# Performance work log

Measured on AMD Instinct MI355X. Metric: run time of the kernel, lower is better.

The kernel has to match this reference:

```python
import math
import jax
import jax.numpy as jnp
from jax import lax

D_MODEL = 1024
BATCH = 8
SEQ = 2048
DEPTH = 4
DEC_BATCH = 32
DEC_SEQ = 32
PAST_LEN = 2048

CHUNK = 64
W_A = D_MODEL // 4
W_B = D_MODEL // 4
W_C = D_MODEL // 4
W_D = D_MODEL // 4
MIX_WIDTH = W_A + W_B + W_C + W_D
POOL_WINDOWS = (2, 4, 8, 16)
N_POOL = 4
POOL_GW = W_A // N_POOL
POOL_HIST = 15
H_B = 4
DH_B = W_B // H_B
BAND_CHUNKS = 8
ATTN_WINDOW = BAND_CHUNKS * CHUNK
REL_CLIP = 256
H_C = 4
DK_C = W_C // H_C
DV_C = W_C // H_C
CONV_W = 4
QKV_C = 3 * W_C
H_D = 4
DK_D = W_D // (2 * H_D)
DV_D = W_D // H_D
WK_D = H_D * DK_D
GLA_RANK = 16
GLA_GATE_NORM = 16.0
D_FF = 4 * D_MODEL
EPS = 1e-6
NEG_INF = -1e30
PROJ_SIZES = (W_A, 3 * W_B, QKV_C, W_C, H_C, H_C, WK_D, WK_D, W_D, W_D, GLA_RANK)
IN_COLS = W_A + 3 * W_B + QKV_C + W_C + 2 * H_C + 2 * WK_D + 2 * W_D + GLA_RANK


def _rmsnorm(x, g):
    xf = x.astype(jnp.float32)
    y = xf * lax.rsqrt(jnp.mean(xf * xf, axis=-1, keepdims=True) + EPS)
    return (y * g.astype(jnp.float32)).astype(x.dtype)


def _l2norm(x):
    return x * lax.rsqrt(jnp.sum(x * x, axis=-1, keepdims=True) + EPS)


def _split_cols(p):
    parts, off = [], 0
    for n in PROJ_SIZES:
        parts.append(p[..., off:off + n])
        off += n
    return parts


def _rel_bias(table, rel):
    idx = jnp.clip(rel, -REL_CLIP, REL_CLIP) + REL_CLIP
    return table.astype(jnp.float32)[:, idx]


def _to_chunks(t, cs):
    b, n = t.shape[0], t.shape[1] // cs
    t = t.reshape((b, n, cs) + t.shape[2:])
    return jnp.transpose(t, (1, 0, 3, 2) + tuple(range(4, t.ndim)))


def _from_chunks(t):
    n, b, h, cs = t.shape[:4]
    t = jnp.transpose(t, (1, 0, 3, 2) + tuple(range(4, t.ndim)))
    return t.reshape((b, n * cs, h) + t.shape[4:])


def _pool_mixer(u, hist, pos0, w_pool, scale):
    b, t = u.shape[:2]
    ext = jnp.concatenate([hist.astype(u.dtype), u], axis=1)
    ef = ext.astype(jnp.float32)
    c0 = jnp.concatenate([jnp.zeros((b, 1, W_A), jnp.float32), jnp.cumsum(ef, axis=1)], axis=1)
    pos = pos0 + jnp.arange(t)
    groups = []
    for gi, win in enumerate(POOL_WINDOWS):
        lo, hi = gi * POOL_GW, (gi + 1) * POOL_GW
        wsum = (c0[:, POOL_HIST + 1:POOL_HIST + 1 + t, lo:hi]
                - c0[:, POOL_HIST + 1 - win:POOL_HIST + 1 - win + t, lo:hi])
        cnt = jnp.minimum(win, pos + 1).astype(jnp.float32)[None, :, None]
        groups.append(wsum / cnt - ef[:, POOL_HIST:, lo:hi])
    pooled = jnp.stack(groups, axis=2)
    y = jnp.einsum('btgc,gcd->btgd', pooled, w_pool.astype(jnp.float32)).reshape(b, t, W_A)
    return (y * scale.astype(jnp.float32)).astype(u.dtype), ext[:, -POOL_HIST:]


def _band_attention_prompt(q, k, v, table):
    b, t = q.shape[:2]
    nc = t // CHUNK
    nb = BAND_CHUNKS + 1
    qc, kc, vc = (a.astype(jnp.float32).reshape(b, nc, CHUNK, H_B, DH_B) for a in (q, k, v))
    pad = ((0, 0), (BAND_CHUNKS, 0), (0, 0), (0, 0), (0, 0))
    kp, vp = jnp.pad(kc, pad), jnp.pad(vc, pad)
    kband = jnp.concatenate([kp[:, j:j + nc] for j in range(nb)], axis=2)
    vband = jnp.concatenate([vp[:, j:j + nc] for j in range(nb)], axis=2)
    qi = jnp.arange(CHUNK)
    kj = jnp.arange(nb * CHUNK)
    bias = _rel_bias(table, kj[None, :] - BAND_CHUNKS * CHUNK - qi[:, None])
    kpos = (jnp.arange(nc)[:, None] - BAND_CHUNKS) * CHUNK + kj[None, :]
    s = jnp.einsum('bnqhd,bnkhd->bnhqk', qc, kband) * (DH_B ** -0.5) + bias[None, None]
    s = jnp.where((kpos >= 0)[None, :, None, None, :], s, NEG_INF)
    p = jax.nn.softmax(s, axis=-1)
    o = jnp.einsum('bnhqk,bnkhd->bnqhd', p, vband)
    return o.reshape(b, t, W_B).astype(q.dtype)


def _attention_sample(q, k, v, k_cache, v_cache, table):
    b, t = q.shape[:2]
    n_cache = k_cache.shape[2]
    kall = jnp.concatenate([k_cache.astype(jnp.float32), jnp.transpose(k, (0, 2, 1, 3)).astype(jnp.float32)], axis=2)
    vall = jnp.concatenate([v_cache.astype(jnp.float32), jnp.transpose(v, (0, 2, 1, 3)).astype(jnp.float32)], axis=2)
    bias = _rel_bias(table, jnp.arange(n_cache + t)[None, :] - n_cache - jnp.arange(t)[:, None])
    s = jnp.einsum('bqhd,bhkd->bhqk', q.astype(jnp.float32), kall) * (DH_B ** -0.5) + bias[None]
    p = jax.nn.softmax(s, axis=-1)
    o = jnp.einsum('bhqk,bhkd->bqhd', p, vall)
    return o.reshape(b, t, W_B).astype(q.dtype)


def _gated_delta_chunked(q, k, v, g, beta, s0):
    t = q.shape[1]
    cs = min(CHUNK, t)
    xs = tuple(_to_chunks(a, cs) for a in (q, k, v, g, beta))
    incl = jnp.tril(jnp.ones((cs, cs), dtype=bool))
    strict = jnp.tril(jnp.ones((cs, cs), dtype=bool), -1)
    eye = jnp.eye(cs, dtype=jnp.float32)

    def step(S, inp):
        qc, kc, vc, gc, bc = inp
        dv = vc.shape[-1]
        G = jnp.cumsum(gc, axis=-1)
        diff = G[..., :, None] - G[..., None, :]
        dec = jnp.where(incl, jnp.exp(jnp.where(incl, diff, 0.0)), 0.0)
        A = jnp.where(strict, bc[..., :, None] * jnp.einsum('bhid,bhjd->bhij', kc, kc) * dec, 0.0)
        rhs = jnp.concatenate([bc[..., None] * vc, (bc * jnp.exp(G))[..., None] * kc], axis=-1)
        sol = lax.linalg.triangular_solve(A + eye, rhs, left_side=True, lower=True, unit_diagonal=True)
        u, w = sol[..., :dv], sol[..., dv:]
        un = u - jnp.einsum('bhik,bhkv->bhiv', w, S)
        qk = jnp.einsum('bhik,bhjk->bhij', qc, kc) * dec
        o = (jnp.einsum('bhik,bhkv->bhiv', qc * jnp.exp(G)[..., None], S)
             + jnp.einsum('bhij,bhjv->bhiv', qk, un))
        gl = G[..., -1:]
        S = (jnp.exp(gl)[..., None] * S
             + jnp.einsum('bhjk,bhjv->bhkv', kc * jnp.exp(gl - G)[..., None], un))
        return S, o

    s_fin, o = lax.scan(step, s0, xs)
    return _from_chunks(o), s_fin


def _gla_chunked(q, k, v, gk, s0):
    t = q.shape[1]
    cs = min(CHUNK, t)
    xs = tuple(_to_chunks(a, cs) for a in (q, k, v, gk))
    incl = jnp.tril(jnp.ones((cs, cs), dtype=bool))[:, :, None]

    def step(S, inp):
        qc, kc, vc, gc = inp
        G = jnp.cumsum(gc, axis=2)
        diff = G[:, :, :, None, :] - G[:, :, None, :, :]
        dec = jnp.where(incl, jnp.exp(jnp.where(incl, diff, 0.0)), 0.0)
        att = jnp.einsum('bhik,bhjk,bhijk->bhij', qc, kc, dec)
        o = (jnp.einsum('bhik,bhkv->bhiv', qc * jnp.exp(G), S)
             + jnp.einsum('bhij,bhjv->bhiv', att, vc))
        gl = G[:, :, -1:, :]
        S = (jnp.exp(gl[:, :, 0, :])[..., None] * S
             + jnp.einsum('bhjk,bhjv->bhkv', kc * jnp.exp(gl - G), vc))
        return S, o

    s_fin, o = lax.scan(step, s0, xs)
    return _from_chunks(o), s_fin


def _delta_mixer(qkv, z, a, bb, conv_hist, s0, conv_w, a_log, dt_bias, norm_g):
    b, t = qkv.shape[:2]
    ext = jnp.concatenate([conv_hist.astype(qkv.dtype), qkv], axis=1)
    acc = ext[:, 0:t] * conv_w[0]
    for j in range(1, CONV_W):
        acc = acc + ext[:, j:j + t] * conv_w[j]
    c = jax.nn.silu(acc.astype(jnp.float32))
    q = _l2norm(c[..., :W_C].reshape(b, t, H_C, DK_C)) * (DK_C ** -0.5)
    k = _l2norm(c[..., W_C:2 * W_C].reshape(b, t, H_C, DK_C))
    v = c[..., 2 * W_C:].reshape(b, t, H_C, DV_C)
    beta = jax.nn.sigmoid(bb.astype(jnp.float32))
    g = -jnp.exp(a_log.astype(jnp.float32)) * jax.nn.softplus(a.astype(jnp.float32) + dt_bias.astype(jnp.float32))
    o, s_new = _gated_delta_chunked(q, k, v, g, beta, s0.astype(jnp.float32))
    o = _rmsnorm(o, norm_g) * jax.nn.silu(z.astype(jnp.float32).reshape(b, t, H_C, DV_C))
    return o.reshape(b, t, W_C).astype(qkv.dtype), ext[:, -(CONV_W - 1):], s_new


def _gla_mixer(q, k, v, gate, gk_low, s0, w_gk, b_gk, norm_g):
    b, t = q.shape[:2]
    gk = jax.nn.log_sigmoid(jnp.einsum('btr,rk->btk', gk_low.astype(jnp.float32), w_gk.astype(jnp.float32))
                            + b_gk.astype(jnp.float32)) / GLA_GATE_NORM
    qh = q.astype(jnp.float32).reshape(b, t, H_D, DK_D) * (DK_D ** -0.5)
    kh = k.astype(jnp.float32).reshape(b, t, H_D, DK_D)
    vh = v.astype(jnp.float32).reshape(b, t, H_D, DV_D)
    o, s_new = _gla_chunked(qh, kh, vh, gk.reshape(b, t, H_D, DK_D), s0.astype(jnp.float32))
    o = _rmsnorm(o, norm_g) * jax.nn.silu(gate.astype(jnp.float32).reshape(b, t, H_D, DV_D))
    return o.reshape(b, t, W_D).astype(q.dtype), s_new


def _trunk(x, pos0, pool_h, kv_h, conv_h, sd_h, sg_h, w):
    (attn_norm_g, w_in, pool_w, pool_scale, rel_bias, conv_w, a_log, dt_bias, delta_norm_g,
     gla_w_gk, gla_b_gk, gla_norm_g, w_out, mlp_norm_g, w_up, w_down, final_norm_g) = w
    b, t = x.shape[:2]
    new_pool, new_k, new_v, new_conv, new_sd, new_sg = [], [], [], [], [], []
    for l in range(DEPTH):
        h = _rmsnorm(x, attn_norm_g[l])
        (u_a, qkv_b, qkv_c, z_c, a_c, b_c, q_d, k_d, v_d, g_d, gk_d) = _split_cols(
            jnp.einsum('btd,dc->btc', h, w_in[l]))
        y_a, st_pool = _pool_mixer(u_a, pool_h[l], pos0, pool_w[l], pool_scale[l])
        q_b, k_b, v_b = (qkv_b[..., i * W_B:(i + 1) * W_B].reshape(b, t, H_B, DH_B) for i in range(3))
        if kv_h is None:
            y_b = _band_attention_prompt(q_b, k_b, v_b, rel_bias[l])
            keep = min(ATTN_WINDOW, t)
            k_rows, v_rows = k_b[:, t - keep:], v_b[:, t - keep:]
        else:
            y_b = _attention_sample(q_b, k_b, v_b, kv_h[0][l], kv_h[1][l], rel_bias[l])
            k_rows, v_rows = k_b, v_b
        y_c, st_conv, st_d = _delta_mixer(qkv_c, z_c, a_c, b_c, conv_h[l], sd_h[l], conv_w[l],
                                          a_log[l], dt_bias[l], delta_norm_g[l])
        y_d, st_g = _gla_mixer(q_d, k_d, v_d, g_d, gk_d, sg_h[l], gla_w_gk[l], gla_b_gk[l], gla_norm_g[l])
        mix = jnp.concatenate([y_a, y_b, y_c, y_d], axis=-1)
        x = x + jnp.einsum('btc,cd->btd', mix, w_out[l])
        h2 = _rmsnorm(x, mlp_norm_g[l])
        up = jnp.square(jax.nn.relu(jnp.einsum('btd,df->btf', h2, w_up[l])))
        x = x + jnp.einsum('btf,fd->btd', up, w_down[l])
        new_pool.append(st_pool.astype(x.dtype))
        new_k.append(jnp.transpose(k_rows, (0, 2, 1, 3)))
        new_v.append(jnp.transpose(v_rows, (0, 2, 1, 3)))
        new_conv.append(st_conv.astype(x.dtype))
        new_sd.append(st_d.astype(x.dtype))
# ... rest of the reference not shown
```

## Files before the change

kernel.hip:

```cpp
#include <hip/hip_runtime.h>
#include <hip/hip_cooperative_groups.h>
#include <cstdio>
#include <cstdint>
namespace cg = cooperative_groups;

#ifndef ONE_LAUNCH
#define ONE_LAUNCH 1
#endif

typedef unsigned short bf16_t;
typedef short bf16x8 __attribute__((ext_vector_type(8)));
typedef float f32x4 __attribute__((ext_vector_type(4)));
typedef unsigned u32x4 __attribute__((ext_vector_type(4)));

constexpr int DM = 1024, NTOK = 17408, NPROMPT = 16384, PC = 3072, INC = 2840, DFF = 4096, DEPTH = 4;
constexpr int C_UA = 0, C_QB = 256, C_KB = 512, C_VB = 768, C_QC = 1024, C_ZC = 1792, C_AC = 2048, C_BC = 2052,
              C_QD = 2056, C_KD = 2184, C_VD = 2312, C_GD = 2568, C_GK = 2824;
constexpr int NITEM = 1152;
constexpr float EPSV = 1e-6f;
constexpr int HALF_LDS = 77824, LDS_BYTES = 2 * HALF_LDS;

constexpr size_t WB_IN = 0, WB_OUT = (size_t)PC * DM, WB_UP = WB_OUT + (size_t)DM * DM, WB_DN = WB_UP + (size_t)DFF * DM,
                 WB_ELEMS = WB_DN + (size_t)DM * DFF;
constexpr size_t OFF_WB0 = 0, OFF_WB1 = WB_ELEMS * 2, OFF_XRES = OFF_WB1 + WB_ELEMS * 2, OFF_XB = OFF_XRES + (size_t)NTOK * DM * 4,
// ... 54 lines not shown
    for (int k0 = 0; k0 < K; k0 += 16) {
        float a[4], b[4];
#pragma unroll
        for (int u = 0; u < 4; ++u) { a[u] = ldf(ap + (k0 + 4 * u) * a_cs); b[u] = ldf(bp + (k0 + 4 * u) * b_rs); }
#pragma unroll
        for (int u = 0; u < 4; ++u) acc = __builtin_amdgcn_mfma_f32_16x16x4f32(a[u], b[u], acc, 0, 0, 0);
    }
    return acc;
}

__device__ __forceinline__ int tid_opaque() { int t = threadIdx.x & 255; asm volatile("" : "+v"(t)); return t; }
__device__ __forceinline__ const float* xin_row(const Params& p, int row) {
    return row < NPROMPT ? p.x_prompt + (size_t)row * DM : p.x_sample + (size_t)(row - NPROMPT) * DM;
}

__device__ void convert_tile(const float* __restrict__ src, bf16_t* __restrict__ dst, int K, int N, const float* __restrict__ g, int tile, char* lds) {
    float* T = (float*)lds;
    const int nkt = K >> 6, kt = tile % nkt, nt = tile / nkt, t = tid_opaque();
    __syncthreads();
#pragma unroll
    for (int i = 0; i < 4; ++i) {
        const int kl = (t >> 4) + 16 * i, k = kt * 64 + kl, nl = (t & 15) * 4, n0 = nt * 64 + nl;
        float4 v = make_float4(0.f, 0.f, 0.f, 0.f);
        if (n0 < N) v = *(const float4*)(src + (size_t)k * N + n0);
        if (g) { const float s = g[k]; v.x *= s; v.y *= s; v.z *= s; v.w *= s; }
        T[(nl + 0) * 65 + kl] = v.x; T[(nl + 1) * 65 + kl] = v.y; T[(nl + 2) * 65 + kl] = v.z; T[(nl + 3) * 65 + kl] = v.w;
    }
    __syncthreads();
    const int n = t >> 2, kc = (t & 3) * 16;
    const float* r = T + n * 65 + kc;
    uint4 a, b;
    a.x = pack2(r[0], r[1]); a.y = pack2(r[2], r[3]); a.z = pack2(r[4], r[5]); a.w = pack2(r[6], r[7]);
    b.x = pack2(r[8], r[9]); b.y = pack2(r[10], r[11]); b.z = pack2(r[12], r[13]); b.w = pack2(r[14], r[15]);
    bf16_t* d = dst + (size_t)(nt * 64 + n) * K + kt * 64 + kc;
    *(uint4*)d = a; *(uint4*)(d + 8) = b;
}
constexpr int CV_IN = 16 * 48, CV_OUT = 16 * 16, CV_UP = 16 * 64, CV_DN = 64 * 16, CV_TOTAL = CV_IN + CV_OUT + CV_UP + CV_DN;
__device__ void convert_layer_item(const Params& p, int l, int it, char* lds) {
    bf16_t* wb = (bf16_t*)(p.ws + ((l & 1) ? OFF_WB1 : OFF_WB0));
    if (it < CV_IN) convert_tile(p.w_in + (size_t)l * DM * INC, wb + WB_IN, DM, INC, p.attn_norm_g + l * DM, it, lds);
    else if ((it -= CV_IN) < CV_OUT) convert_tile(p.w_out + (size_t)l * DM * DM, wb + WB_OUT, DM, DM, nullptr, it, lds);
    else if ((it -= CV_OUT) < CV_UP) convert_tile(p.w_up + (size_t)l * DM * DFF, wb + WB_UP, DM, DFF, p.mlp_norm_g + l * DM, it, lds);
    else { it -= CV_UP; convert_tile(p.w_down + (size_t)l * DFF * DM, wb + WB_DN, DFF, DM, nullptr, it, lds); }
}

__device__ void prologue_rows(const Params& p, int it) {
    const int w = tid_opaque() >> 6, lane = tid_opaque() & 63, row = it * 4 + w;
    const float* x = xin_row(p, row);
    float* xres = (float*)(p.ws + OFF_XRES) + (size_t)row * DM;
    bf16_t* xb = (bf16_t*)(p.ws + OFF_XB) + (size_t)row * DM;
    float* ssq = (float*)(p.ws + OFF_SSQ);
    float s = 0.f;
// ... 260 lines not shown
#pragma unroll
        for (int j = 0; j < 4; ++j) acc += bf2f(Raw[(tok + j) * 192 + ch]) * cw[j * 768 + cwi];
        const float cv = siluf(acc);
        if (which == 0) X[tok * 129 + 64 + d] = cv; else if (which == 1) Ks[tok * 65 + d] = cv; else X[tok * 129 + d] = cv;
    }
    __syncthreads();
    for (int tok = w; tok < cs; tok += 4) {
        const float kv = Ks[tok * 65 + lane], qv = X[tok * 129 + 64 + lane];
        const float sk = wave_sum(kv * kv), sq = wave_sum(qv * qv);
        Ks[tok * 65 + lane] = kv * rsqrtf(sk + EPSV);
        X[tok * 129 + 64 + lane] = qv * rsqrtf(sq + EPSV) * 0.125f;
    }
    if (t < cs) {
        const float a = bf2f(P[(size_t)(it.row0 + t) * PC + C_AC + h]), bb = bf2f(P[(size_t)(it.row0 + t) * PC + C_BC + h]);
        const float xs = a + p.dt_bias[l * 4 + h];
        const float sp = xs > 20.f ? xs : log1pf(expf(xs));
        Gs[t] = -expf(p.a_log[l * 4 + h]) * sp;
        Bs[t] = 1.f / (1.f + expf(-bb));
    }
    __syncthreads();
    if (w == 0) {
        float v = lane < cs ? Gs[lane] : 0.f;
#pragma unroll
        for (int o = 1; o < 64; o <<= 1) { const float n = __shfl_up(v, o); if (lane >= o) v += n; }
        if (lane < cs) Gs[lane] = v;
    }
    __syncthreads();
    const bool act = (w * 16 < cs);
    f32x4 qreg[4];
    if (act) {
        f32x4 aK[4], aQ[4];
// ... 105 lines not shown
    float* GL = (float*)(lds + 67072);
    float* WG = (float*)(lds + 71424);
    float* Tot = (float*)(lds + 73472);
    __syncthreads();
    for (int e = t; e < cs * 16; e += 256) GL[(e >> 4) * 17 + (e & 15)] = bf2f(P[(size_t)(it.row0 + (e >> 4)) * PC + C_GK + (e & 15)]);
    for (int e = t; e < 512; e += 256) WG[e] = p.gla_w_gk[(size_t)(l * 16 + (e >> 5)) * 128 + h * 32 + (e & 31)];
    __syncthreads();
    for (int e = t; e < cs * 32; e += 256) {
        const int tok = e >> 5, kk = e & 31;
        const bf16_t* pr = P + (size_t)(it.row0 + tok) * PC;
        Qg[tok * 33 + kk] = bf2f(pr[C_QD + h * 32 + kk]);
        Kn[tok * 33 + kk] = bf2f(pr[C_KD + h * 32 + kk]);
        float x = p.gla_b_gk[l * 128 + h * 32 + kk];
#pragma unroll
        for (int r = 0; r < 16; ++r) x += GL[tok * 17 + r] * WG[r * 32 + kk];
        const float ls = fminf(x, 0.f) - log1pf(expf(-fabsf(x)));
        Gs[tok * 33 + kk] = ls * (1.f / 16.f);
    }
    for (int e = t; e < cs * 64; e += 256) {
        const int tok = e >> 6, d = e & 63;
        Vs[tok * 65 + d] = bf2f(P[(size_t)(it.row0 + tok) * PC + C_VD + h * 64 + d]);
    }
    __syncthreads();
    {
        const int kk = t & 31, part = t >> 5, n = cs >> 3;
        float loc = 0.f;
        for (int i = 0; i < n; ++i) loc += Gs[(part * n + i) * 33 + kk];
        Tot[part * 32 + kk] = loc;
        __syncthreads();
        float base = 0.f;
        for (int pp = 0; pp < part; ++pp) base += Tot[pp * 32 + kk];
// ... 34 lines not shown
    if (act) {
        bf16_t* oO = (bf16_t*)(p.ws + OFF_REG + R_GO0) + (size_t)item * 4096;
#pragma unroll
        for (int vt = 0; vt < 4; ++vt) {
            f32x4 z = (f32x4){0.f, 0.f, 0.f, 0.f};
            f32x4 co = mm16(Att + w * 16 * 65, 65, 1, Vs + vt * 16, 65, 1, cs, z, lane);
#pragma unroll
            for (int r = 0; r < 4; ++r) oO[(w * 16 + fq * 4 + r) * 64 + vt * 16 + fr] = f2bf(co[r]);
        }
    }
}

__device__ void delta_scan(const Params& p, int l, int idx, char* lds) {
    const int t = tid_opaque(), lane = t & 63, w = t >> 6, fr = lane & 15, fq = lane >> 4;
    float* Sl = (float*)lds;
    int item0, nsteps, v0; float* outp; const float* s0 = nullptr;
    if (idx < 128) { const int bh = idx >> 2; v0 = (idx & 3) * 16; item0 = bh * 32; nsteps = 32; outp = p.out + O_DELTAP + ((size_t)l * 32 + bh) * 4096; }
    else { const int s = idx - 128, bh = s >> 2; v0 = (s & 3) * 16; item0 = 1024 + bh; nsteps = 1; outp = p.out + O_DELTAS + ((size_t)l * 128 + bh) * 4096;
           s0 = p.state_delta + ((size_t)l * 128 + bh) * 4096; }
    const float* gM = (const float*)(p.ws + OFF_REG + R_DM);
    const float* gN = (const float*)(p.ws + OFF_REG + R_DN);
    float* gS = (float*)(p.ws + OFF_REG + R_DS);
    f32x4 sreg;
#pragma unroll
    for (int r = 0; r < 4; ++r) sreg[r] = s0 ? s0[(w * 16 + fq * 4 + r) * 64 + v0 + fr] : 0.f;
    __syncthreads();
#pragma unroll
    for (int r = 0; r < 4; ++r) Sl[(w * 16 + fq * 4 + r) * 17 + fr] = sreg[r];
    __syncthreads();
    for (int c = 0; c < nsteps; ++c) {
        const size_t ib = (size_t)(item0 + c) * 4096;
        float aM[16];
#pragma unroll
        for (int kk = 0; kk < 16; ++kk) aM[kk] = gM[ib + (w * 16 + fr) * 64 + kk * 4 + fq];
        f32x4 acc;
#pragma unroll
        for (int r = 0; r < 4; ++r) { const int a = w * 16 + fq * 4 + r; acc[r] = gN[ib + a * 64 + v0 + fr]; gS[ib + a * 64 + v0 + fr] = sreg[r]; }
#pragma unroll
        for (int kk = 0; kk < 16; ++kk) acc = __builtin_amdgcn_mfma_f32_16x16x4f32(aM[kk], Sl[(kk * 4 + fq) * 17 + fr], acc, 0, 0, 0);
        __syncthreads();
        sreg = acc;
#pragma unroll
        for (int r = 0; r < 4; ++r) Sl[(w * 16 + fq * 4 + r) * 17 + fr] = sreg[r];
        __syncthreads();
    }
#pragma unroll
    for (int r = 0; r < 4; ++r) outp[(w * 16 + fq * 4 + r) * 64 + v0 + fr] = sreg[r];
}

__device__ void gla_scan(const Params& p, int l, int idx) {
    const int t = tid_opaque();
    int item0, nsteps, e; float* outp; float S = 0.f;
    if (idx < 256) { const int bh = idx >> 3; e = (idx & 7) * 256 + t; item0 = bh * 32; nsteps = 32; outp = p.out + O_GLAP + ((size_t)l * 32 + bh) * 2048; }
    else { const int s = idx - 256, bh = s >> 3; e = (s & 7) * 256 + t; item0 = 1024 + bh; nsteps = 1; outp = p.out + O_GLAS + ((size_t)l * 128 + bh) * 2048;
           S = p.state_gla[((size_t)l * 128 + bh) * 2048 + e]; }
    const float* gN = (const float*)(p.ws + OFF_REG + R_GN);
    const float* gD = (const float*)(p.ws + OFF_REG + R_GD);
    float* gS = (float*)(p.ws + OFF_REG + R_GS);
    const int a = e >> 6;
    for (int c = 0; c < nsteps; ++c) {
        const size_t ib = (size_t)(item0 + c);
        gS[ib * 2048 + e] = S;
        S = gD[ib * 32 + a] * S + gN[ib * 2048 + e];
    }
    outp[e] = S;
}

__device__ void attn_item(const Params& p, int l, int item, char* lds) {
    bf16_t* Ks = (bf16_t*)lds;
    bf16_t* Vt = (bf16_t*)(lds + 9216);
    float* bias = (float*)(lds + 18432);
    const bf16_t* P = (const bf16_t*)(p.ws + OFF_REG + R_P);
    bf16_t* mix = (bf16_t*)(p.ws + OFF_REG + R_MIX);
    const int t = tid_opaque(), lane = t & 63, w = t >> 6, fr = lane & 15, fq = lane >> 4;
    int b, h, c = 0, nq, qrow0, nkb, kb0 = 0; bool sample;
    if (item < 1024) { b = item >> 7; c = (item >> 2) & 31; h = item & 3; nq = 64; qrow0 = b * 2048 + c * 64; kb0 = c > 8 ? c - 8 : 0; nkb = c - kb0 + 1; sample = false; }
    else { const int s = item - 1024; b = s >> 2; h = s & 3; nq = 32; qrow0 = NPROMPT + b * 32; nkb = 9; sample = true; }
    __syncthreads();
    for (int i = t; i < 513; i += 256) bias[i] = p.rel_bias[(size_t)(l * 4 + h) * 513 + i];
    const bool act = (w * 16 < nq);
    bf16x8 qf0 = {0, 0, 0, 0, 0, 0, 0, 0}, qf1 = qf0;
    if (act) { const bf16_t* qp = P + (size_t)(qrow0 + w * 16 + fr) * PC + C_QB + h * 64 + fq * 8; qf0 = *(const bf16x8*)qp; qf1 = *(const bf16x8*)(qp + 32); }
    float m = -1e30f, lsum = 0.f;
    f32x4 o[4];
#pragma unroll
    for (int i = 0; i < 4; ++i) o[i] = (f32x4){0.f, 0.f, 0.f, 0.f};
    const int qi = w * 16 + fr;
    const int key = t >> 2, dc = (t & 3) * 16;
    for (int kb = 0; kb < nkb; ++kb) {
        int nvalid = 64, relbase;
        uint4 k0, k1, v0, v1;
        if (!sample) {
            relbase = (kb0 + kb - c) * 64;
            const bf16_t* kp = P + (size_t)(b * 2048 + (kb0 + kb) * 64 + key) * PC + C_KB + h * 64 + dc;
            k0 = *(const uint4*)kp; k1 = *(const uint4*)(kp + 8); v0 = *(const uint4*)(kp + 256); v1 = *(const uint4*)(kp + 264);
        } else if (kb < 8) {
            relbase = kb * 64 - 512;
            const size_t off = ((((size_t)l * 32 + b) * 4 + h) * 512 + kb * 64 + key) * 64 + dc;
            const float4* kp = (const float4*)(p.cache_k + off); const float4* vp = (const float4*)(p.cache_v + off);
            float4 a = kp[0], bb = kp[1], cc = kp[2], dd = kp[3];
            k0.x = pack2(a.x, a.y); k0.y = pack2(a.z, a.w); k0.z = pack2(bb.x, bb.y); k0.w = pack2(bb.z, bb.w);
            k1.x = pack2(cc.x, cc.y); k1.y = pack2(cc.z, cc.w); k1.z = pack2(dd.x, dd.y); k1.w = pack2(dd.z, dd.w);
            a = vp[0]; bb = vp[1]; cc = vp[2]; dd = vp[3];
            v0.x = pack2(a.x, a.y); v0.y = pack2(a.z, a.w); v0.z = pack2(bb.x, bb.y); v0.w = pack2(bb.z, bb.w);
            v1.x = pack2(cc.x, cc.y); v1.y = pack2(cc.z, cc.w); v1.z = pack2(dd.x, dd.y); v1.w = pack2(dd.z, dd.w);
        } else {
            relbase = 0; nvalid = 32;
            k0 = make_uint4(0, 0, 0, 0); k1 = k0; v0 = k0; v1 = k0;
            if (key < 32) {
                const bf16_t* kp = P + (size_t)(NPROMPT + b * 32 + key) * PC + C_KB + h * 64 + dc;
                k0 = *(const uint4*)kp; k1 = *(const uint4*)(kp + 8); v0 = *(const uint4*)(kp + 256); v1 = *(const uint4*)(kp + 264);
            }
        }
        __syncthreads();
        *(uint4*)(Ks + key * 72 + dc) = k0; *(uint4*)(Ks + key * 72 + dc + 8) = k1;
        {
            const unsigned vv[8] = {v0.x, v0.y, v0.z, v0.w, v1.x, v1.y, v1.z, v1.w};
#pragma unroll
            for (int j = 0; j < 8; ++j) { Vt[(dc + 2 * j) * 72 + key] = (bf16_t)(vv[j] & 0xffffu); Vt[(dc + 2 * j + 1) * 72 + key] = (bf16_t)(vv[j] >> 16); }
        }
        __syncthreads();
        if (act) {
            f32x4 s[4];
#pragma unroll
            for (int tt = 0; tt < 4; ++tt) {
                const bf16_t* kr = Ks + (tt * 16 + fr) * 72 + fq * 8;
                f32x4 z = (f32x4){0.f, 0.f, 0.f, 0.f};
                z = __builtin_amdgcn_mfma_f32_16x16x32_bf16(*(const bf16x8*)kr, qf0, z, 0, 0, 0);
                z = __builtin_amdgcn_mfma_f32_16x16x32_bf16(*(const bf16x8*)(kr + 32), qf1, z, 0, 0, 0);
                s[tt] = z;
            }
            float mb = -1e30f;
#pragma unroll
            for (int tt = 0; tt < 4; ++tt)
#pragma unroll
                for (int r = 0; r < 4; ++r) {
                    const int kj = tt * 16 + fq * 4 + r;
                    int rel = relbase + kj - qi; rel = rel < -256 ? -256 : (rel > 256 ? 256 : rel);
                    float sc = s[tt][r] * 0.125f + bias[rel + 256];
                    sc = (kj < nvalid) ? sc : -1e30f;
                    s[tt][r] = sc; mb = fmaxf(mb, sc);
                }
            mb = fmaxf(mb, __shfl_xor(mb, 16)); mb = fmaxf(mb, __shfl_xor(mb, 32));
            const float mn = fmaxf(m, mb), alpha = __expf(m - mn);
            m = mn;
            float ps = 0.f;
#pragma unroll
            for (int tt = 0; tt < 4; ++tt)
#pragma unroll
                for (int r = 0; r < 4; ++r) { const float pv = __expf(s[tt][r] - mn); s[tt][r] = pv; ps += pv; }
            lsum = lsum * alpha + ps;
#pragma unroll
            for (int dt = 0; dt < 4; ++dt) o[dt] *= alpha;
#pragma unroll
            for (int u = 0; u < 2; ++u) {
// ... 19 lines not shown
    }
}

__device__ void delta_out(const Params& p, int l, int item, char* lds) {
    const Item it = decode_item(item);
    const int cs = it.cs, h = it.h, t = tid_opaque(), lane = t & 63, w = t >> 6, fr = lane & 15, fq = lane >> 4;
    bf16_t* Rl = (bf16_t*)lds;
    float* Sl = (float*)(lds + 8448);
    const bf16_t* gR = (const bf16_t*)(p.ws + OFF_REG + R_DR) + (size_t)item * 4096;
    const bf16_t* gO = (const bf16_t*)(p.ws + OFF_REG + R_DO0) + (size_t)item * 4096;
    const float* gS = (const float*)(p.ws + OFF_REG + R_DS) + (size_t)item * 4096;
    const bf16_t* P = (const bf16_t*)(p.ws + OFF_REG + R_P);
    bf16_t* mix = (bf16_t*)(p.ws + OFF_REG + R_MIX);
    __syncthreads();
    for (int e = t; e < cs * 64; e += 256) Rl[(e >> 6) * 66 + (e & 63)] = gR[e];
    for (int e = t; e < 4096; e += 256) Sl[(e >> 6) * 65 + (e & 63)] = gS[e];
    __syncthreads();
    if (w * 16 < cs) {
        f32x4 acc[4]; float ss[4] = {0.f, 0.f, 0.f, 0.f};
#pragma unroll
        for (int vt = 0; vt < 4; ++vt) {
#pragma unroll
            for (int r = 0; r < 4; ++r) acc[vt][r] = bf2f(gO[(w * 16 + fq * 4 + r) * 64 + vt * 16 + fr]);
            acc[vt] = mm16(Rl + w * 16 * 66, 66, 1, Sl + vt * 16, 65, 1, 64, acc[vt], lane);
#pragma unroll
            for (int r = 0; r < 4; ++r) ss[r] += acc[vt][r] * acc[vt][r];
        }
#pragma unroll
        for (int r = 0; r < 4; ++r) {
            float s = ss[r];
            s += __shfl_xor(s, 1); s += __shfl_xor(s, 2); s += __shfl_xor(s, 4); s += __shfl_xor(s, 8);
            const float rs = rsqrtf(s * (1.f / 64.f) + EPSV);
// ... 7 lines not shown
        }
    }
}
__device__ void gla_out(const Params& p, int l, int item, char* lds) {
    const Item it = decode_item(item);
    const int cs = it.cs, h = it.h, t = tid_opaque(), lane = t & 63, w = t >> 6, fr = lane & 15, fq = lane >> 4;
    bf16_t* Ql = (bf16_t*)lds;
    float* Sl = (float*)(lds + 4352);
    const bf16_t* gQ = (const bf16_t*)(p.ws + OFF_REG + R_GQ) + (size_t)item * 2048;
    const bf16_t* gO = (const bf16_t*)(p.ws + OFF_REG + R_GO0) + (size_t)item * 4096;
    const float* gS = (const float*)(p.ws + OFF_REG + R_GS) + (size_t)item * 2048;
    const bf16_t* P = (const bf16_t*)(p.ws + OFF_REG + R_P);
    bf16_t* mix = (bf16_t*)(p.ws + OFF_REG + R_MIX);
    __syncthreads();
    for (int e = t; e < cs * 32; e += 256) Ql[(e >> 5) * 34 + (e & 31)] = gQ[e];
    for (int e = t; e < 2048; e += 256) Sl[(e >> 6) * 65 + (e & 63)] = gS[e];
    __syncthreads();
    if (w * 16 < cs) {
        f32x4 acc[4]; float ss[4] = {0.f, 0.f, 0.f, 0.f};
#pragma unroll
        for (int vt = 0; vt < 4; ++vt) {
#pragma unroll
            for (int r = 0; r < 4; ++r) acc[vt][r] = bf2f(gO[(w * 16 + fq * 4 + r) * 64 + vt * 16 + fr]);
            acc[vt] = mm16(Ql + w * 16 * 34, 34, 1, Sl + vt * 16, 65, 1, 32, acc[vt], lane);
#pragma unroll
            for (int r = 0; r < 4; ++r) ss[r] += acc[vt][r] * acc[vt][r];
        }
#pragma unroll
        for (int r = 0; r < 4; ++r) {
            float s = ss[r];
            s += __shfl_xor(s, 1); s += __shfl_xor(s, 2); s += __shfl_xor(s, 4); s += __shfl_xor(s, 8);
            const float rs = rsqrtf(s * (1.f / 64.f) + EPSV);
            const int row = it.row0 + w * 16 + fq * 4 + r;
#pragma unroll
            for (int vt = 0; vt < 4; ++vt) {
                const int v = vt * 16 + fr;
                const float z = bf2f(P[(size_t)row * PC + C_GD + h * 64 + v]);
                mix[(size_t)row * DM + 768 + h * 64 + v] = f2bf(acc[vt][r] * rs * p.gla_norm_g[l * 64 + v] * siluf(z));
            }
        }
    }
}

__device__ void pool_item(const Params& p, int l, int item, char* lds) {
    const int tile = item >> 2, g = item & 3, win = 2 << g;
    const int t = tid_opaque(), lane = t & 63, w = t >> 6, fr = lane & 15, fq = lane >> 4;
    float* Wl = (float*)lds;
    float* U = (float*)(lds + 16640);
    float* Pl = (float*)(lds + 28672);
    const bf16_t* P = (const bf16_t*)(p.ws + OFF_REG + R_P);
    bf16_t* mix = (bf16_t*)(p.ws + OFF_REG + R_MIX);
    int b, t0, row0; bool sample;
    if (tile < 512) { b = tile >> 6; t0 = (tile & 63) * 32; row0 = b * 2048 + t0; sample = false; }
    else { b = tile - 512; t0 = 0; row0 = NPROMPT + b * 32; sample = true; }
    __syncthreads();
    for (int e = t; e < 4096; e += 256) Wl[(e >> 6) * 65 + (e & 63)] = p.pool_w[((size_t)(l * 4 + g) * 64) * 64 + e];
    for (int e = t; e < 47 * 64; e += 256) {
        const int r = e >> 6, ch = e & 63, tt = r - 15;
        float v;
        if (t0 + tt >= 0) v = bf2f(P[(size_t)(row0 + tt) * PC + C_UA + g * 64 + ch]);
        else v = sample ? p.cache_pool[((size_t)(l * 32 + b) * 15 + (15 + tt)) * 256 + g * 64 + ch] : 0.f;
        U[e] = v;
    }
    __syncthreads();
    for (int e = t; e < 32 * 64; e += 256) {
        const int tt = e >> 6, ch = e & 63;
        float s = 0.f;
        for (int j = 0; j < win; ++j) s += U[(15 + tt - j) * 64 + ch];
        const int pos1 = t0 + tt + 1;
        const float cnt = (sample || pos1 > win) ? (float)win : (float)pos1;
        Pl[tt * 65 + ch] = s / cnt - U[(15 + tt) * 64 + ch];
    }
    __syncthreads();
#pragma unroll
    for (int mt = 0; mt < 2; ++mt) {
        f32x4 z = (f32x4){0.f, 0.f, 0.f, 0.f};
        f32x4 y = mm16(Pl + mt * 16 * 65, 65, 1, Wl + w * 16, 65, 1, 64, z, lane);
        const int d = g * 64 + w * 16 + fr;
        const float sc = p.pool_scale[l * 256 + d];
#pragma unroll
        for (int r = 0; r < 4; ++r) mix[(size_t)(row0 + mt * 16 + fq * 4 + r) * DM + d] = f2bf(y[r] * sc);
    }
}

__device__ void copy_outs(const Params& p, int l) {
    const bf16_t* P = (const bf16_t*)(p.ws + OFF_REG + R_P);
    int t512 = threadIdx.x; asm volatile("" : "+v"(t512));
    const size_t gt = (size_t)blockIdx.x * 512 + t512, gs = (size_t)gridDim.x * 512;
    for (size_t e = gt; e < 2 * 1048576; e += gs) {
        const int kv = (int)(e >> 20), r = (int)(e & 1048575), d = r & 63, j = (r >> 6) & 511, h = (r >> 15) & 3, b = r >> 17;
        p.out[(kv ? O_VP : O_KP) + (size_t)l * 1048576 + r] = bf2f(P[(size_t)(b * 2048 + 1536 + j) * PC + (kv ? C_VB : C_KB) + h * 64 + d]);
    }
    for (size_t e = gt; e < 2 * 262144; e += gs) {
        const int kv = (int)(e >> 18), r = (int)(e & 262143), d = r & 63, j = (r >> 6) & 31, h = (r >> 11) & 3, b = r >> 13;
        p.out[(kv ? O_VS : O_KS) + (size_t)l * 262144 + r] = bf2f(P[(size_t)(NPROMPT + b * 32 + j) * PC + (kv ? C_VB : C_KB) + h * 64 + d]);
    }
    for (size_t e = gt; e < 40 * 3840; e += gs) {
// ... 42 lines not shown
        }
        return;
    }
    if (ph == 1 + 7 * DEPTH) { ITEMS(NTOK / 4) { final_rows(p, 2 * k_ + half); } return; }
    const int l = (ph - 1) / 7, sp = (ph - 1) % 7;
    const bf16_t* wb = (const bf16_t*)(p.ws + ((l & 1) ? OFF_WB1 : OFF_WB0));
    float* ssq = (float*)(p.ws + OFF_SSQ);
    bf16_t* xb = (bf16_t*)(p.ws + OFF_XB);
    float* xres = (float*)(p.ws + OFF_XRES);
    if (sp == 0) {
        EpiNorm<0> e; e.O = (bf16_t*)(p.ws + OFF_REG + R_P); e.ldc = PC; e.ssq = ssq;
        gemm_run(lds0, xb, wb + WB_IN, PC, DM, e);
    } else if (sp == 1) {
        ITEMS(2 * NITEM) { const int it = 2 * k_ + half; if (it < NITEM) delta_prep(p, l, it, lds); else gla_prep(p, l, it - NITEM, lds); }
    } else if (sp == 2) {
        ITEMS(128 + 256 + NITEM + 512 + 1024) {
            int i = 2 * k_ + half;
            if (i < 128) delta_scan(p, l, i, lds);
            else if ((i -= 128) < 256) gla_scan(p, l, i);
            else if ((i -= 256) < NITEM) attn_item(p, l, i, lds);
            else if ((i -= NITEM) < 512) delta_scan(p, l, 128 + i, lds);
            else gla_scan(p, l, 256 + (i - 512));
        }
    } else if (sp == 3) {
        const int ncv = (l + 1 < DEPTH) ? CV_TOTAL : 0;
        ITEMS(2 * NITEM + 2176 + ncv) {
            int i = 2 * k_ + half;
            if (i < NITEM) delta_out(p, l, i, lds);
            else if ((i -= NITEM) < NITEM) gla_out(p, l, i, lds);
            else if ((i -= NITEM) < 2176) pool_item(p, l, i, lds);
            else convert_layer_item(p, l + 1, i - 2176, lds);
        }
        copy_outs(p, l);
    } else if (sp == 4) {
        EpiRes e; e.xres = xres; e.xb = xb; e.ssq = ssq;
        gemm_run(lds0, (const bf16_t*)(p.ws + OFF_REG + R_MIX), wb + WB_OUT, DM, DM, e);
    } else if (sp == 5) {
        EpiNorm<1> e; e.O = (bf16_t*)(p.ws + OFF_REG); e.ldc = DFF; e.ssq = ssq;
        gemm_run(lds0, xb, wb + WB_UP, DFF, DM, e);
    } else {
        EpiRes e; e.xres = xres; e.xb = xb; e.ssq = ssq;
        gemm_run(lds0, (const bf16_t*)(p.ws + OFF_REG), wb + WB_DN, DM, DFF, e);
    }
}
#define XB_TMO      128
#define XB_XCNT(j)  (256  + 64 * (j))
// ... 107 lines not shown
```

Measured before the change: 4.717 ms.

## Batch weight-convert tiles, prefetch scans and attention KV, merge pool groups, fold sample states

Several independent changes land together. Weight conversion now handles four 64x64 tiles per item, with all loads issued before the LDS transpose. The delta and GLA scans drop the single-step sample path, and their sample state updates are moved into delta_out and gla_out. The delta scan double-buffers its state in LDS and prefetches the next chunk's operands, and attention prefetches the next KV block while computing the current one. Pooling now handles all four channel groups in one item with vectorised loads, and softplus/logsigmoid switch to fast intrinsics, which lowers accuracy slightly and uses more registers.

```diff
diff --git a/kernel.hip b/kernel.hip
--- a/kernel.hip
+++ b/kernel.hip
@@ -92,28 +92,42 @@
     return row < NPROMPT ? p.x_prompt + (size_t)row * DM : p.x_sample + (size_t)(row - NPROMPT) * DM;
 }
 
-__device__ void convert_tile(const float* __restrict__ src, bf16_t* __restrict__ dst, int K, int N, const float* __restrict__ g, int tile, char* lds) {
+__device__ void convert_tile(const float* __restrict__ src, bf16_t* __restrict__ dst, int K, int N, const float* __restrict__ g, int item, char* lds) {
     float* T = (float*)lds;
-    const int nkt = K >> 6, kt = tile % nkt, nt = tile / nkt, t = tid_opaque();
-    __syncthreads();
-#pragma unroll
-    for (int i = 0; i < 4; ++i) {
-        const int kl = (t >> 4) + 16 * i, k = kt * 64 + kl, nl = (t & 15) * 4, n0 = nt * 64 + nl;
-        float4 v = make_float4(0.f, 0.f, 0.f, 0.f);
-        if (n0 < N) v = *(const float4*)(src + (size_t)k * N + n0);
-        if (g) { const float s = g[k]; v.x *= s; v.y *= s; v.z *= s; v.w *= s; }
-        T[(nl + 0) * 65 + kl] = v.x; T[(nl + 1) * 65 + kl] = v.y; T[(nl + 2) * 65 + kl] = v.z; T[(nl + 3) * 65 + kl] = v.w;
-    }
+    const int nk4 = K >> 8, k4 = item % nk4, nt = item / nk4, t = tid_opaque();
+    const int nl = (t & 15) * 4, n0 = nt * 64 + nl;
+    float4 v[16];
+#pragma unroll
+    for (int q = 0; q < 4; ++q)
+#pragma unroll
+        for (int i = 0; i < 4; ++i) {
+            const int k = k4 * 256 + q * 64 + (t >> 4) + 16 * i;
+            float4 x = make_float4(0.f, 0.f, 0.f, 0.f);
+            if (n0 < N) x = *(const float4*)(src + (size_t)k * N + n0);
+            if (g) { const float sc = g[k]; x.x *= sc; x.y *= sc; x.z *= sc; x.w *= sc; }
+            v[q * 4 + i] = x;
+        }
+    __syncthreads();
+#pragma unroll
+    for (int q = 0; q < 4; ++q)
+#pragma unroll
+        for (int i = 0; i < 4; ++i) {
+            float* Tq = T + q * (64 * 65); const int kl = (t >> 4) + 16 * i; const float4 x = v[q * 4 + i];
+            Tq[(nl + 0) * 65 + kl] = x.x; Tq[(nl + 1) * 65 + kl] = x.y; Tq[(nl + 2) * 65 + kl] = x.z; Tq[(nl + 3) * 65 + kl] = x.w;
+        }
     __syncthreads();
     const int n = t >> 2, kc = (t & 3) * 16;
-    const float* r = T + n * 65 + kc;
-    uint4 a, b;
-    a.x = pack2(r[0], r[1]); a.y = pack2(r[2], r[3]); a.z = pack2(r[4], r[5]); a.w = pack2(r[6], r[7]);
-    b.x = pack2(r[8], r[9]); b.y = pack2(r[10], r[11]); b.z = pack2(r[12], r[13]); b.w = pack2(r[14], r[15]);
-    bf16_t* d = dst + (size_t)(nt * 64 + n) * K + kt * 64 + kc;
-    *(uint4*)d = a; *(uint4*)(d + 8) = b;
-}
-constexpr int CV_IN = 16 * 48, CV_OUT = 16 * 16, CV_UP = 16 * 64, CV_DN = 64 * 16, CV_TOTAL = CV_IN + CV_OUT + CV_UP + CV_DN;
+#pragma unroll
+    for (int q = 0; q < 4; ++q) {
+        const float* r = T + q * (64 * 65) + n * 65 + kc;
+        u32x4 a, b;
+        a[0] = pack2(r[0], r[1]); a[1] = pack2(r[2], r[3]); a[2] = pack2(r[4], r[5]); a[3] = pack2(r[6], r[7]);
+        b[0] = pack2(r[8], r[9]); b[1] = pack2(r[10], r[11]); b[2] = pack2(r[12], r[13]); b[3] = pack2(r[14], r[15]);
+        bf16_t* d = dst + (size_t)(nt * 64 + n) * K + k4 * 256 + q * 64 + kc;
+        *(u32x4*)d = a; *(u32x4*)(d + 8) = b;
+    }
+}
+constexpr int CV_IN = 4 * 48, CV_OUT = 4 * 16, CV_UP = 4 * 64, CV_DN = 16 * 16, CV_TOTAL = CV_IN + CV_OUT + CV_UP + CV_DN;
 __device__ void convert_layer_item(const Params& p, int l, int it, char* lds) {
     bf16_t* wb = (bf16_t*)(p.ws + ((l & 1) ? OFF_WB1 : OFF_WB0));
     if (it < CV_IN) convert_tile(p.w_in + (size_t)l * DM * INC, wb + WB_IN, DM, INC, p.attn_norm_g + l * DM, it, lds);
@@ -404,7 +418,7 @@
     if (t < cs) {
         const float a = bf2f(P[(size_t)(it.row0 + t) * PC + C_AC + h]), bb = bf2f(P[(size_t)(it.row0 + t) * PC + C_BC + h]);
         const float xs = a + p.dt_bias[l * 4 + h];
-        const float sp = xs > 20.f ? xs : log1pf(expf(xs));
+        const float sp = fmaxf(xs, 0.f) + __logf(1.f + __expf(-fabsf(xs)));
         Gs[t] = -expf(p.a_log[l * 4 + h]) * sp;
         Bs[t] = 1.f / (1.f + expf(-bb));
     }
@@ -540,7 +554,7 @@
         float x = p.gla_b_gk[l * 128 + h * 32 + kk];
 #pragma unroll
         for (int r = 0; r < 16; ++r) x += GL[tok * 17 + r] * WG[r * 32 + kk];
-        const float ls = fminf(x, 0.f) - log1pf(expf(-fabsf(x)));
+        const float ls = fminf(x, 0.f) - __logf(1.f + __expf(-fabsf(x)));
         Gs[tok * 33 + kk] = ls * (1.f / 16.f);
     }
     for (int e = t; e < cs * 64; e += 256) {
@@ -605,34 +619,37 @@
 __device__ void delta_scan(const Params& p, int l, int idx, char* lds) {
     const int t = tid_opaque(), lane = t & 63, w = t >> 6, fr = lane & 15, fq = lane >> 4;
     float* Sl = (float*)lds;
-    int item0, nsteps, v0; float* outp; const float* s0 = nullptr;
-    if (idx < 128) { const int bh = idx >> 2; v0 = (idx & 3) * 16; item0 = bh * 32; nsteps = 32; outp = p.out + O_DELTAP + ((size_t)l * 32 + bh) * 4096; }
-    else { const int s = idx - 128, bh = s >> 2; v0 = (s & 3) * 16; item0 = 1024 + bh; nsteps = 1; outp = p.out + O_DELTAS + ((size_t)l * 128 + bh) * 4096;
-           s0 = p.state_delta + ((size_t)l * 128 + bh) * 4096; }
-    const float* gM = (const float*)(p.ws + OFF_REG + R_DM);
-    const float* gN = (const float*)(p.ws + OFF_REG + R_DN);
-    float* gS = (float*)(p.ws + OFF_REG + R_DS);
-    f32x4 sreg;
-#pragma unroll
-    for (int r = 0; r < 4; ++r) sreg[r] = s0 ? s0[(w * 16 + fq * 4 + r) * 64 + v0 + fr] : 0.f;
-    __syncthreads();
-#pragma unroll
-    for (int r = 0; r < 4; ++r) Sl[(w * 16 + fq * 4 + r) * 17 + fr] = sreg[r];
-    __syncthreads();
-    for (int c = 0; c < nsteps; ++c) {
-        const size_t ib = (size_t)(item0 + c) * 4096;
-        float aM[16];
-#pragma unroll
-        for (int kk = 0; kk < 16; ++kk) aM[kk] = gM[ib + (w * 16 + fr) * 64 + kk * 4 + fq];
-        f32x4 acc;
-#pragma unroll
-        for (int r = 0; r < 4; ++r) { const int a = w * 16 + fq * 4 + r; acc[r] = gN[ib + a * 64 + v0 + fr]; gS[ib + a * 64 + v0 + fr] = sreg[r]; }
-#pragma unroll
-        for (int kk = 0; kk < 16; ++kk) acc = __builtin_amdgcn_mfma_f32_16x16x4f32(aM[kk], Sl[(kk * 4 + fq) * 17 + fr], acc, 0, 0, 0);
-        __syncthreads();
+    const int bh = idx >> 2, v0 = (idx & 3) * 16, item0 = bh * 32;
+    float* outp = p.out + O_DELTAP + ((size_t)l * 32 + bh) * 4096;
+    const float* gM = (const float*)(p.ws + OFF_REG + R_DM) + (size_t)item0 * 4096 + (w * 16 + fr) * 64 + fq;
+    const float* gN = (const float*)(p.ws + OFF_REG + R_DN) + (size_t)item0 * 4096 + (w * 16 + fq * 4) * 64 + v0 + fr;
+    float* gS = (float*)(p.ws + OFF_REG + R_DS) + (size_t)item0 * 4096 + (w * 16 + fq * 4) * 64 + v0 + fr;
+    f32x4 sreg = (f32x4){0.f, 0.f, 0.f, 0.f};
+    __syncthreads();
+#pragma unroll
+    for (int r = 0; r < 4; ++r) Sl[(w * 16 + fq * 4 + r) * 17 + fr] = 0.f;
+    float aMn[16]; f32x4 accn;
+#pragma unroll
+    for (int kk = 0; kk < 16; ++kk) aMn[kk] = gM[kk * 4];
+#pragma unroll
+    for (int r = 0; r < 4; ++r) accn[r] = gN[r * 64];
+    __syncthreads();
+    for (int c = 0; c < 32; ++c) {
+        float aM[16]; f32x4 acc = accn;
+#pragma unroll
+        for (int kk = 0; kk < 16; ++kk) aM[kk] = aMn[kk];
+        const size_t nb = (size_t)(c < 31 ? c + 1 : 31) * 4096;
+#pragma unroll
+        for (int kk = 0; kk < 16; ++kk) aMn[kk] = gM[nb + kk * 4];
+#pragma unroll
+        for (int r = 0; r < 4; ++r) { accn[r] = gN[nb + r * 64]; gS[(size_t)c * 4096 + r * 64] = sreg[r]; }
+        const float* Sc = Sl + (c & 1) * (64 * 17);
+        float* Sn = Sl + ((c + 1) & 1) * (64 * 17);
+#pragma unroll
+        for (int kk = 0; kk < 16; ++kk) acc = __builtin_amdgcn_mfma_f32_16x16x4f32(aM[kk], Sc[(kk * 4 + fq) * 17 + fr], acc, 0, 0, 0);
         sreg = acc;
 #pragma unroll
-        for (int r = 0; r < 4; ++r) Sl[(w * 16 + fq * 4 + r) * 17 + fr] = sreg[r];
+        for (int r = 0; r < 4; ++r) Sn[(w * 16 + fq * 4 + r) * 17 + fr] = sreg[r];
         __syncthreads();
     }
 #pragma unroll
@@ -641,19 +658,14 @@
 
 __device__ void gla_scan(const Params& p, int l, int idx) {
     const int t = tid_opaque();
-    int item0, nsteps, e; float* outp; float S = 0.f;
-    if (idx < 256) { const int bh = idx >> 3; e = (idx & 7) * 256 + t; item0 = bh * 32; nsteps = 32; outp = p.out + O_GLAP + ((size_t)l * 32 + bh) * 2048; }
-    else { const int s = idx - 256, bh = s >> 3; e = (s & 7) * 256 + t; item0 = 1024 + bh; nsteps = 1; outp = p.out + O_GLAS + ((size_t)l * 128 + bh) * 2048;
-           S = p.state_gla[((size_t)l * 128 + bh) * 2048 + e]; }
-    const float* gN = (const float*)(p.ws + OFF_REG + R_GN);
-    const float* gD = (const float*)(p.ws + OFF_REG + R_GD);
-    float* gS = (float*)(p.ws + OFF_REG + R_GS);
-    const int a = e >> 6;
-    for (int c = 0; c < nsteps; ++c) {
-        const size_t ib = (size_t)(item0 + c);
-        gS[ib * 2048 + e] = S;
-        S = gD[ib * 32 + a] * S + gN[ib * 2048 + e];
-    }
+    const int bh = idx >> 3, e = (idx & 7) * 256 + t, item0 = bh * 32, a = e >> 6;
+    float* outp = p.out + O_GLAP + ((size_t)l * 32 + bh) * 2048;
+    const float* gN = (const float*)(p.ws + OFF_REG + R_GN) + (size_t)item0 * 2048 + e;
+    const float* gD = (const float*)(p.ws + OFF_REG + R_GD) + (size_t)item0 * 32 + a;
+    float* gS = (float*)(p.ws + OFF_REG + R_GS) + (size_t)item0 * 2048 + e;
+    float S = 0.f;
+#pragma unroll 8
+    for (int c = 0; c < 32; ++c) { gS[(size_t)c * 2048] = S; S = gD[c * 32] * S + gN[(size_t)c * 2048]; }
     outp[e] = S;
 }
 
@@ -678,9 +690,9 @@
     for (int i = 0; i < 4; ++i) o[i] = (f32x4){0.f, 0.f, 0.f, 0.f};
     const int qi = w * 16 + fr;
     const int key = t >> 2, dc = (t & 3) * 16;
-    for (int kb = 0; kb < nkb; ++kb) {
-        int nvalid = 64, relbase;
-        uint4 k0, k1, v0, v1;
+    uint4 k0, k1, v0, v1; int nvalid = 64, relbase = 0;
+    auto load_kv = [&](int kb) {
+        nvalid = 64;
         if (!sample) {
             relbase = (kb0 + kb - c) * 64;
             const bf16_t* kp = P + (size_t)(b * 2048 + (kb0 + kb) * 64 + key) * PC + C_KB + h * 64 + dc;
@@ -703,6 +715,10 @@
                 k0 = *(const uint4*)kp; k1 = *(const uint4*)(kp + 8); v0 = *(const uint4*)(kp + 256); v1 = *(const uint4*)(kp + 264);
             }
         }
+    };
+    load_kv(0);
+    for (int kb = 0; kb < nkb; ++kb) {
+        const int cur_nvalid = nvalid, cur_relbase = relbase;
         __syncthreads();
         *(uint4*)(Ks + key * 72 + dc) = k0; *(uint4*)(Ks + key * 72 + dc + 8) = k1;
         {
@@ -711,6 +727,7 @@
             for (int j = 0; j < 8; ++j) { Vt[(dc + 2 * j) * 72 + key] = (bf16_t)(vv[j] & 0xffffu); Vt[(dc + 2 * j + 1) * 72 + key] = (bf16_t)(vv[j] >> 16); }
         }
         __syncthreads();
+        if (kb + 1 < nkb) load_kv(kb + 1);
         if (act) {
             f32x4 s[4];
 #pragma unroll
@@ -727,9 +744,9 @@
 #pragma unroll
                 for (int r = 0; r < 4; ++r) {
                     const int kj = tt * 16 + fq * 4 + r;
-                    int rel = relbase + kj - qi; rel = rel < -256 ? -256 : (rel > 256 ? 256 : rel);
+                    int rel = cur_relbase + kj - qi; rel = rel < -256 ? -256 : (rel > 256 ? 256 : rel);
                     float sc = s[tt][r] * 0.125f + bias[rel + 256];
-                    sc = (kj < nvalid) ? sc : -1e30f;
+                    sc = (kj < cur_nvalid) ? sc : -1e30f;
                     s[tt][r] = sc; mb = fmaxf(mb, sc);
                 }
             mb = fmaxf(mb, __shfl_xor(mb, 16)); mb = fmaxf(mb, __shfl_xor(mb, 32));
@@ -779,8 +796,23 @@
     bf16_t* mix = (bf16_t*)(p.ws + OFF_REG + R_MIX);
     __syncthreads();
     for (int e = t; e < cs * 64; e += 256) Rl[(e >> 6) * 66 + (e & 63)] = gR[e];
-    for (int e = t; e < 4096; e += 256) Sl[(e >> 6) * 65 + (e & 63)] = gS[e];
-    __syncthreads();
+    const float* sS = it.sample ? p.state_delta + ((size_t)l * 128 + it.b * 4 + h) * 4096 : gS;
+    for (int e = t; e < 4096; e += 256) Sl[(e >> 6) * 65 + (e & 63)] = sS[e];
+    __syncthreads();
+    if (it.sample) {
+        const float* gM = (const float*)(p.ws + OFF_REG + R_DM) + (size_t)item * 4096;
+        const float* gN = (const float*)(p.ws + OFF_REG + R_DN) + (size_t)item * 4096;
+        float* so = p.out + O_DELTAS + ((size_t)l * 128 + it.b * 4 + h) * 4096;
+#pragma unroll
+        for (int vt = 0; vt < 4; ++vt) {
+            f32x4 a;
+#pragma unroll
+            for (int r = 0; r < 4; ++r) a[r] = gN[(w * 16 + fq * 4 + r) * 64 + vt * 16 + fr];
+            a = mm16(gM + w * 16 * 64, 64, 1, Sl + vt * 16, 65, 1, 64, a, lane);
+#pragma unroll
+            for (int r = 0; r < 4; ++r) so[(w * 16 + fq * 4 + r) * 64 + vt * 16 + fr] = a[r];
+        }
+    }
     if (w * 16 < cs) {
         f32x4 acc[4]; float ss[4] = {0.f, 0.f, 0.f, 0.f};
 #pragma unroll
@@ -818,7 +850,14 @@
     bf16_t* mix = (bf16_t*)(p.ws + OFF_REG + R_MIX);
     __syncthreads();
     for (int e = t; e < cs * 32; e += 256) Ql[(e >> 5) * 34 + (e & 31)] = gQ[e];
-    for (int e = t; e < 2048; e += 256) Sl[(e >> 6) * 65 + (e & 63)] = gS[e];
+    const float* sS = it.sample ? p.state_gla + ((size_t)l * 128 + it.b * 4 + h) * 2048 : gS;
+    for (int e = t; e < 2048; e += 256) Sl[(e >> 6) * 65 + (e & 63)] = sS[e];
+    if (it.sample) {
+        const float* gN = (const float*)(p.ws + OFF_REG + R_GN) + (size_t)item * 2048;
+        const float* gD = (const float*)(p.ws + OFF_REG + R_GD) + (size_t)item * 32;
+        float* so = p.out + O_GLAS + ((size_t)l * 128 + it.b * 4 + h) * 2048;
+        for (int e = t; e < 2048; e += 256) so[e] = gD[e >> 6] * sS[e] + gN[e];
+    }
     __syncthreads();
     if (w * 16 < cs) {
         f32x4 acc[4]; float ss[4] = {0.f, 0.f, 0.f, 0.f};
@@ -846,45 +885,53 @@
     }
 }
 
-__device__ void pool_item(const Params& p, int l, int item, char* lds) {
-    const int tile = item >> 2, g = item & 3, win = 2 << g;
+__device__ void pool_item(const Params& p, int l, int tile, char* lds) {
     const int t = tid_opaque(), lane = t & 63, w = t >> 6, fr = lane & 15, fq = lane >> 4;
-    float* Wl = (float*)lds;
-    float* U = (float*)(lds + 16640);
-    float* Pl = (float*)(lds + 28672);
+    float* U = (float*)lds;
+    float* Pl = (float*)lds;
     const bf16_t* P = (const bf16_t*)(p.ws + OFF_REG + R_P);
     bf16_t* mix = (bf16_t*)(p.ws + OFF_REG + R_MIX);
     int b, t0, row0; bool sample;
     if (tile < 512) { b = tile >> 6; t0 = (tile & 63) * 32; row0 = b * 2048 + t0; sample = false; }
     else { b = tile - 512; t0 = 0; row0 = NPROMPT + b * 32; sample = true; }
     __syncthreads();
-    for (int e = t; e < 4096; e += 256) Wl[(e >> 6) * 65 + (e & 63)] = p.pool_w[((size_t)(l * 4 + g) * 64) * 64 + e];
     for (int e = t; e < 47 * 64; e += 256) {
-        const int r = e >> 6, ch = e & 63, tt = r - 15;
-        float v;
-        if (t0 + tt >= 0) v = bf2f(P[(size_t)(row0 + tt) * PC + C_UA + g * 64 + ch]);
-        else v = sample ? p.cache_pool[((size_t)(l * 32 + b) * 15 + (15 + tt)) * 256 + g * 64 + ch] : 0.f;
-        U[e] = v;
-    }
-    __syncthreads();
-    for (int e = t; e < 32 * 64; e += 256) {
-        const int tt = e >> 6, ch = e & 63;
-        float s = 0.f;
-        for (int j = 0; j < win; ++j) s += U[(15 + tt - j) * 64 + ch];
-        const int pos1 = t0 + tt + 1;
-        const float cnt = (sample || pos1 > win) ? (float)win : (float)pos1;
-        Pl[tt * 65 + ch] = s / cnt - U[(15 + tt) * 64 + ch];
-    }
-    __syncthreads();
-#pragma unroll
-    for (int mt = 0; mt < 2; ++mt) {
-        f32x4 z = (f32x4){0.f, 0.f, 0.f, 0.f};
-        f32x4 y = mm16(Pl + mt * 16 * 65, 65, 1, Wl + w * 16, 65, 1, 64, z, lane);
-        const int d = g * 64 + w * 16 + fr;
-        const float sc = p.pool_scale[l * 256 + d];
-#pragma unroll
-        for (int r = 0; r < 4; ++r) mix[(size_t)(row0 + mt * 16 + fq * 4 + r) * DM + d] = f2bf(y[r] * sc);
-    }
+        const int r = e >> 6, ch = (e & 63) * 4, tt = r - 15;
+        float4 v = make_float4(0.f, 0.f, 0.f, 0.f);
+        if (t0 + tt >= 0) { const uint2 q = *(const uint2*)(P + (size_t)(row0 + tt) * PC + C_UA + ch);
+            v.x = __uint_as_float(q.x << 16); v.y = __uint_as_float(q.x & 0xffff0000u); v.z = __uint_as_float(q.y << 16); v.w = __uint_as_float(q.y & 0xffff0000u); }
+        else if (sample) v = *(const float4*)(p.cache_pool + ((size_t)(l * 32 + b) * 15 + (15 + tt)) * 256 + ch);
+        *(float4*)(U + r * 256 + ch) = v;
+    }
+    __syncthreads();
+    float pv[32];
+    {
+        const int ch = t, g = ch >> 6, win = 2 << g;
+#pragma unroll
+        for (int tt = 0; tt < 32; ++tt) {
+            float s = 0.f;
+            for (int j = 0; j < win; ++j) s += U[(15 + tt - j) * 256 + ch];
+            const int pos1 = t0 + tt + 1;
+            const float cnt = (sample || pos1 > win) ? (float)win : (float)pos1;
+            pv[tt] = s / cnt - U[(15 + tt) * 256 + ch];
+        }
+    }
+    __syncthreads();
+#pragma unroll
+    for (int tt = 0; tt < 32; ++tt) Pl[(t >> 6) * (32 * 68) + tt * 68 + (t & 63)] = pv[tt];
+    __syncthreads();
+    const float* Wg = p.pool_w + (size_t)(l * 4 + w) * 4096;
+#pragma unroll
+    for (int mt = 0; mt < 2; ++mt)
+#pragma unroll
+        for (int ct = 0; ct < 4; ++ct) {
+            f32x4 z = (f32x4){0.f, 0.f, 0.f, 0.f};
+            const f32x4 y = mm16(Pl + w * (32 * 68) + mt * 16 * 68, 68, 1, Wg + ct * 16, 64, 1, 64, z, lane);
+            const int d = w * 64 + ct * 16 + fr;
+            const float sc = p.pool_scale[l * 256 + d];
+#pragma unroll
+            for (int r = 0; r < 4; ++r) mix[(size_t)(row0 + mt * 16 + fq * 4 + r) * DM + d] = f2bf(y[r] * sc);
+        }
 }
 
 __device__ void copy_outs(const Params& p, int l) {
@@ -957,22 +1004,20 @@
     } else if (sp == 1) {
         ITEMS(2 * NITEM) { const int it = 2 * k_ + half; if (it < NITEM) delta_prep(p, l, it, lds); else gla_prep(p, l, it - NITEM, lds); }
     } else if (sp == 2) {
-        ITEMS(128 + 256 + NITEM + 512 + 1024) {
+        ITEMS(128 + 256 + NITEM) {
             int i = 2 * k_ + half;
             if (i < 128) delta_scan(p, l, i, lds);
             else if ((i -= 128) < 256) gla_scan(p, l, i);
-            else if ((i -= 256) < NITEM) attn_item(p, l, i, lds);
-            else if ((i -= NITEM) < 512) delta_scan(p, l, 128 + i, lds);
-            else gla_scan(p, l, 256 + (i - 512));
+            else attn_item(p, l, i - 256, lds);
         }
     } else if (sp == 3) {
         const int ncv = (l + 1 < DEPTH) ? CV_TOTAL : 0;
-        ITEMS(2 * NITEM + 2176 + ncv) {
+        ITEMS(2 * NITEM + 544 + ncv) {
             int i = 2 * k_ + half;
             if (i < NITEM) delta_out(p, l, i, lds);
             else if ((i -= NITEM) < NITEM) gla_out(p, l, i, lds);
-            else if ((i -= NITEM) < 2176) pool_item(p, l, i, lds);
-            else convert_layer_item(p, l + 1, i - 2176, lds);
+            else if ((i -= NITEM) < 544) pool_item(p, l, i, lds);
+            else convert_layer_item(p, l + 1, i - 544, lds);
         }
         copy_outs(p, l);
     } else if (sp == 4) {
```

New measurement: 4.523 ms. 4.1% less time.
